# Performance work log

Measured on AMD Instinct MI355X. Metric: run time of the kernel, lower is better.

## Reference

```python
import math, functools
import jax, jax.numpy as jnp
from jax import lax
import numpy as np

D_MODEL = 2048
BATCH = 2
SEQ = 4096
DEPTH = 4
DEC_BATCH = 8
DEC_SEQ = 4
PAST_LEN = 16384

D_FF = 5504
EPS = 1e-6
N_BRANCH = 4
CONV_WIDTH = 3
W_CONV = 512
ATTN_GROUPS = ((128, 1), (512, 4), (2048, 16))
HEADS_PER_GROUP = 4
ATTN_HEAD_DIM = 64
N_ATTN_HEADS = HEADS_PER_GROUP * len(ATTN_GROUPS)
W_ATTN = N_ATTN_HEADS * ATTN_HEAD_DIM
ATTN_OUT = HEADS_PER_GROUP * ATTN_HEAD_DIM
GLA_HEADS = 4
GLA_DK = 64
GLA_DV = 128
GLA_LOW_RANK = 16
GLA_TAU = 16.0
GLA_CHUNK = 64
POOL_WINDOWS = (2, 4, 8, 16)
POOL_GROUP = 128
W_POOL = POOL_GROUP * len(POOL_WINDOWS)
POOL_HIST = max(POOL_WINDOWS) - 1
IN_SIZES = (W_CONV, W_CONV, W_CONV, W_ATTN, W_ATTN, W_ATTN,
            GLA_HEADS * GLA_DK, GLA_HEADS * GLA_DK, GLA_HEADS * GLA_DV, GLA_HEADS * GLA_DV,
            GLA_LOW_RANK, W_POOL, N_BRANCH * D_MODEL)
N_IN = sum(IN_SIZES)


def rmsnorm(x, g):
    xf = x.astype(jnp.float32)
    xf = xf * lax.rsqrt(jnp.mean(xf * xf, axis=-1, keepdims=True) + EPS)
    return xf.astype(x.dtype) * g


def swiglu(x, w_gate, w_up, w_down):
    return (jax.nn.silu(x @ w_gate) * (x @ w_up)) @ w_down


def alibi_slopes():
    i = jnp.arange(1, N_ATTN_HEADS + 1, dtype=jnp.float32)
    return jnp.exp2(-8.0 * i / N_ATTN_HEADS)


def short_conv(u, buf, w):
    T = u.shape[1]
    ext = jnp.concatenate([buf.astype(u.dtype), u], axis=1)
    z = ext[:, 0:T] * w[0]
    for i in range(1, CONV_WIDTH):
        z = z + ext[:, i:i + T] * w[i]
    return z, ext[:, T:]


def pool_mix(u, buf, pos0, w_grp, scale):
    B, T, _ = u.shape
    G = len(POOL_WINDOWS)
    ext = jnp.concatenate([buf.astype(u.dtype), u], axis=1)
    cs = jnp.cumsum(ext.astype(jnp.float32), axis=1)
    cs = jnp.pad(cs, ((0, 0), (1, 0), (0, 0))).reshape(B, POOL_HIST + T + 1, G, POOL_GROUP)
    pos = (pos0 + jnp.arange(T)).astype(jnp.float32)
    hi = cs[:, POOL_HIST + 1:]
    means = []
    for g, w in enumerate(POOL_WINDOWS):
        lo = cs[:, POOL_HIST + 1 - w: POOL_HIST + 1 - w + T, g]
        cnt = jnp.minimum(float(w), pos + 1.0)
        means.append((hi[:, :, g] - lo) / cnt[None, :, None])
    d = jnp.stack(means, axis=2) - u.reshape(B, T, G, POOL_GROUP).astype(jnp.float32)
    y = jnp.einsum('btgc,gcd->btgd', d.astype(u.dtype), w_grp).reshape(B, T, W_POOL) * scale
    return y, ext[:, T:]


def dilated_attn_prompt(q, k, v, slopes, window, dil):
    B, S, H, E = q.shape
    nk = window // dil
    M = S // dil
    nb = -(-M // nk)
    Mp = nb * nk

    def sub(a):
        a = a.reshape(B, M, dil, H, E).transpose(0, 2, 1, 3, 4)
        a = jnp.pad(a, ((0, 0), (0, 0), (0, Mp - M), (0, 0), (0, 0)))
        return a.reshape(B, dil, nb, nk, H, E)

    def with_prev(a):
        prev = jnp.pad(a, ((0, 0), (0, 0), (1, 0), (0, 0), (0, 0), (0, 0)))[:, :, :-1]
        return jnp.concatenate([prev, a], axis=3)

    qb = sub(q)
    kb = with_prev(sub(k))
    vb = with_prev(sub(v))
    s = jnp.einsum('brnqhe,brnkhe->brnhqk', qb, kb).astype(jnp.float32) / math.sqrt(E)
    qi = jnp.arange(nk)[:, None]
    ki = jnp.arange(2 * nk)[None, :]
    dist = qi - ki + nk
    key_sub = jnp.arange(nb)[:, None, None] * nk + ki[None] - nk
    valid = (dist >= 0) & (dist <= nk) & (key_sub >= 0)
    s = s - slopes[:, None, None] * (dist * dil).astype(jnp.float32)
    s = jnp.where(valid[:, None], s, -jnp.inf)
    m = jnp.max(s, axis=-1, keepdims=True)
    p = jnp.exp(s - m)
    l = jnp.sum(p, axis=-1, keepdims=True)
    o = jnp.einsum('brnhqk,brnkhe->brnhqe', p, vb.astype(jnp.float32)) / l
    lse = (m + jnp.log(l))[..., 0]

    def unsub(a):
        a = jnp.moveaxis(a, 3, 4)
        a = a.reshape((B, dil, Mp) + a.shape[4:])[:, :, :M]
        return jnp.moveaxis(a, 1, 2).reshape((B, S) + a.shape[3:])

    return unsub(o), unsub(lse)


def dilated_attn_sample(q, k_all, v_all, slopes, window, dil):
    B, T, H, E = q.shape
    L = k_all.shape[1] - T
    nk = window // dil
    steps = jnp.arange(nk + 1)
    idx = L + jnp.arange(T)[:, None] - steps[None, :] * dil
    valid = idx >= 0
    idx = jnp.maximum(idx, 0)
    kk = k_all[:, idx]
    vv = v_all[:, idx]
    s = jnp.einsum('bthe,btkhe->bthk', q, kk).astype(jnp.float32) / math.sqrt(E)
    s = s - slopes[:, None] * (steps * dil).astype(jnp.float32)[None, :]
    s = jnp.where(valid[:, None, :], s, -jnp.inf)
    m = jnp.max(s, axis=-1, keepdims=True)
    p = jnp.exp(s - m)
    l = jnp.sum(p, axis=-1, keepdims=True)
    o = jnp.einsum('bthk,btkhe->bthe', p, vv.astype(jnp.float32)) / l
    lse = (m + jnp.log(l))[..., 0]
    return o, lse


def merge_groups(outs, lses):
    w = jax.nn.softmax(jnp.stack(lses, 0), axis=0)
    o = jnp.sum(w[..., None] * jnp.stack(outs, 0), axis=0)
    return o.reshape(o.shape[:2] + (-1,))


def attend_prompt(q, k, v, slopes):
    outs, lses, bufs = [], [], []
    for g, (window, dil) in enumerate(ATTN_GROUPS):
        hs = slice(g * HEADS_PER_GROUP, (g + 1) * HEADS_PER_GROUP)
        o, lse = dilated_attn_prompt(q[:, :, hs], k[:, :, hs], v[:, :, hs], slopes[hs], window, dil)
        outs.append(o)
        lses.append(lse)
        n_keep = min(window, q.shape[1])
        bufs.append(jnp.stack([k[:, -n_keep:, hs], v[:, -n_keep:, hs]], axis=2))
    return merge_groups(outs, lses).astype(q.dtype), bufs


def attend_sample(q, k, v, slopes, caches):
    outs, lses, bufs = [], [], []
    for g, (window, dil) in enumerate(ATTN_GROUPS):
        hs = slice(g * HEADS_PER_GROUP, (g + 1) * HEADS_PER_GROUP)
        buf = caches[g]
        L = buf.shape[1]
        k_all = jnp.concatenate([buf[:, :, 0].astype(k.dtype), k[:, :, hs]], axis=1)
        v_all = jnp.concatenate([buf[:, :, 1].astype(v.dtype), v[:, :, hs]], axis=1)
        o, lse = dilated_attn_sample(q[:, :, hs], k_all, v_all, slopes[hs], window, dil)
        outs.append(o)
        lses.append(lse)
        bufs.append(jnp.stack([k_all[:, -L:], v_all[:, -L:]], axis=2))
    return merge_groups(outs, lses).astype(q.dtype), bufs


def gla_chunked(q, k, v, log_a, S0):
    B, T, H, K = q.shape
    V = v.shape[-1]
    C = min(GLA_CHUNK, T)
    n = -(-T // C)
    Tp = n * C

    def blocks(a):
        a = jnp.pad(a.astype(jnp.float32), ((0, 0), (0, Tp - T), (0, 0), (0, 0)))
        return a.reshape(B, n, C, H, a.shape[-1]).transpose(1, 0, 3, 2, 4)

    qf, kf, vf = blocks(q), blocks(k), blocks(v)
    b = jnp.cumsum(blocks(log_a), axis=3)
    b_last = b[:, :, :, -1:]
    q_t = qf * jnp.exp(b)
    k_t = kf * jnp.exp(-b)
    k_end = kf * jnp.exp(b_last - b)
    mask = jnp.tril(jnp.ones((C, C), dtype=bool))
    A = jnp.where(mask, jnp.einsum('nbhtk,nbhsk->nbhts', q_t, k_t), 0.0)
    o_intra = jnp.einsum('nbhts,nbhsv->nbhtv', A, vf)
    dS = jnp.einsum('nbhsk,nbhsv->nbhkv', k_end, vf)
    decay = jnp.exp(b_last[:, :, :, 0])

    def step(S, inp):
        dec, d = inp
        return dec[..., None] * S + d, S

    S_fin, S_prev = lax.scan(step, S0.astype(jnp.float32), (decay, dS))
    o = o_intra + jnp.einsum('nbhtk,nbhkv->nbhtv', q_t, S_prev)
    o = o.transpose(1, 0, 3, 2, 4).reshape(B, Tp, H, V)[:, :T]
    return o.astype(q.dtype), S_fin.astype(S0.dtype)


def token_mix(xn, p, conv_buf, pool_buf, gla_state, pos0, attend):
    B, T, _ = xn.shape
    split_at = np.cumsum(IN_SIZES)[:-1].tolist()
    (c_b, c_c, c_h, a_q, a_k, a_v, g_q, g_k, g_v, g_r, g_lr, pool_in, gate_in) = jnp.split(
        xn @ p['w_in'], split_at, axis=-1)
    z, conv_new = short_conv(c_c * c_h, conv_buf, p['conv_w'])
    y_a = c_b * z
    hd = (B, T, N_ATTN_HEADS, ATTN_HEAD_DIM)
    q = rmsnorm(a_q.reshape(hd), p['q_gain'])
    k = rmsnorm(a_k.reshape(hd), p['k_gain'])
    y_b, win_new = attend(q, k, a_v.reshape(hd))
    gq = g_q.reshape(B, T, GLA_HEADS, GLA_DK) * (GLA_DK ** -0.5)
    gk = g_k.reshape(B, T, GLA_HEADS, GLA_DK)
    gv = g_v.reshape(B, T, GLA_HEADS, GLA_DV)
    log_a = jax.nn.log_sigmoid((g_lr @ p['gla_w_a2'] + p['gla_b_a']).astype(jnp.float32)) / GLA_TAU
    o, gla_new = gla_chunked(gq, gk, gv, log_a.reshape(B, T, GLA_HEADS, GLA_DK), gla_state)
    y_c = rmsnorm(o, p['gla_norm']).reshape(B, T, GLA_HEADS * GLA_DV) * jax.nn.silu(g_r)
    y_d, pool_new = pool_mix(pool_in, pool_buf, pos0, p['pool_w'], p['pool_scale'])
    gates = jax.nn.sigmoid(gate_in.reshape(B, T, N_BRANCH, D_MODEL))
    merged = (gates[:, :, 0] * (y_a @ p['up_a']) + gates[:, :, 1] * (y_b @ p['up_b'])
              + gates[:, :, 2] * (y_c @ p['up_c']) + gates[:, :, 3] * (y_d @ p['up_d']))
    return merged @ p['w_out'], (conv_new, win_new, gla_new, pool_new)


def decoder_layer(x, p, conv_buf, pool_buf, gla_state, pos0, attend):
    x = x + 0.5 * swiglu(rmsnorm(x, p['n_ff1']), p['ff1_gate'], p['ff1_up'], p['ff1_down'])
    mix, new_state = token_mix(rmsnorm(x, p['n_mix']), p, conv_buf, pool_buf, gla_state, pos0, attend)
    x = x + mix
    x = x + 0.5 * swiglu(rmsnorm(x, p['n_ff2']), p['ff2_gate'], p['ff2_up'], p['ff2_down'])
    return x, new_state


def setup_inputs(seed: int = 0) -> dict:
    key = jax.random.key(seed)
    keys = iter(jax.random.split(key, 40))

    def nrm(shape, scale=1.0):
        return jax.random.normal(next(keys), shape, jnp.float32) * scale

    def gain(shape):
        return 1.0 + 0.02 * jax.random.normal(next(keys), shape, jnp.float32)

    d = {}
    d['x_prompt'] = nrm((BATCH, SEQ, D_MODEL))
    d['x_sample'] = nrm((DEC_BATCH, DEC_SEQ, D_MODEL))
    d['state_conv'] = nrm((DEPTH, DEC_BATCH, CONV_WIDTH - 1, W_CONV))
    for window, _ in ATTN_GROUPS:
        d['cache_w%d_kv' % window] = nrm((DEPTH, DEC_BATCH, min(window, PAST_LEN), 2, HEADS_PER_GROUP, ATTN_HEAD_DIM))
    d['state_gla'] = nrm((DEPTH, DEC_BATCH, GLA_HEADS, GLA_DK, GLA_DV))
# ... rest of the reference not shown
```

## Files before the change

kernel.hip:

```cpp
#include <hip/hip_runtime.h>
#include <cstdio>
#include <cstdint>
#include <cstring>
#ifndef PROBE_DUP
#define PROBE_DUP 0
#endif
namespace pg8 {
#define PG8_LAS __attribute__((address_space(3)))
typedef unsigned short bf16_t;
typedef short bf16x8 __attribute__((ext_vector_type(8)));
typedef float f32x4 __attribute__((ext_vector_type(4)));
typedef unsigned u32x4 __attribute__((ext_vector_type(4)));
constexpr int BM = 256, BK = 64, HALF = 128, HTB = HALF * BK * 2  , STAGE_BYTES = 8 * HTB, NXCD = 8, WGM = 8;

__host__ __device__ __forceinline__ int lds_byte(int r, int c) { const int st = (r >> 4) * 2 + (c >> 5), rr = r & 15, cc = c & 31, ob = rr * 64 + cc * 2; return st * 1024 + (ob ^ (((ob >> 9) & 1) << 5)); }
__host__ __device__ __forceinline__ void stage_rc(int b, int& R, int& C) { const int st = b / 1024, sb = b % 1024, swz = sb ^ (((sb >> 9) & 1) << 5); R = (st >> 1) * 16 + swz / 64; C = (st & 1) * 32 + (swz % 64) / 2; }
__host__ __device__ __forceinline__ int perm32(int rho) { const int n = rho >> 4, i = rho & 15; return 8 * (i >> 2) + 4 * n + (i & 3); }

struct Unit { int pm, pn, ri; };
struct Gemm { const bf16_t* A; const bf16_t* Bt; int M, N, K; };

struct StaticOrder {
    int nM, nN, nwg, G, c, rep;
    __host__ __device__ void init(int M, int N, int G_, int c_, int rep_ = 1) { nM = M / BM; nN = N / BM; nwg = nM * nN; G = G_; c = c_; rep = rep_; }
// ... 185 lines not shown
constexpr int YK = 1792, YO_A = 0, YO_B = 512, YO_C = 768, YO_D = 1280;
constexpr size_t WS_YCAT = WS_GATE + (size_t)MPAD * 8192 * 2;
constexpr size_t WS_AO = WS_YCAT + (size_t)MPAD * YK * 2;
constexpr size_t WS_LSE = WS_AO + (size_t)MPAD * 768 * 4;
constexpr size_t WS_DS = WS_LSE + (size_t)MPAD * 12 * 4;
constexpr size_t WS_DEC = WS_DS + (size_t)8 * 64 * 64 * 128 * 4;
constexpr size_t WS_SP = WS_DEC + (size_t)8 * 64 * 64 * 4;
constexpr size_t WS_PM = WS_SP + (size_t)8 * 64 * 64 * 128 * 2;
constexpr size_t WS_MRG = WS_PM + (size_t)(MPAD - MP) * DM * 4;
constexpr size_t WS_W = WS_MRG + SZ_ROW2K_BF;
constexpr size_t WE_GU1 = 0;
constexpr size_t WE_D1 = WE_GU1 + (size_t)NGU * DM;
constexpr size_t WE_IN = WE_D1 + (size_t)DM * DFF;
constexpr size_t WE_UPCAT = WE_IN + (size_t)NWIN * DM;
constexpr size_t WE_OUT = WE_UPCAT + (size_t)DM * YK;
constexpr size_t WE_GU2 = WE_OUT + (size_t)DM * DM;
constexpr size_t WE_D2 = WE_GU2 + (size_t)NGU * DM;
constexpr size_t WE_LAYER = WE_D2 + (size_t)DM * DFF;
static_assert(WE_LAYER == 104857600, "layer weights");
constexpr size_t WS_END = WS_W + (size_t)DEPTH * WE_LAYER * 2;
static_assert(WS_X % 256 == 0 && WS_W % 256 == 0 && WS_LSE % 256 == 0 && WS_DS % 256 == 0, "alignment");

constexpr int CW_BAR = 4096;
constexpr size_t CTL_SS = 65536;
constexpr float SS_FIX = 16777216.0f;
static_assert(CTL_SS + 12 * (size_t)MPAD * 8 <= CTL_ZERO_BYTES, "SS fits the zeroed control region");

constexpr int RING_OFF = 0, RING_BYTES = 131072;
constexpr int LDSCTL_OFF = RING_BYTES, MISC_OFF = LDSCTL_OFF + 320;
constexpr int LDS_BYTES = 147456;

#define GAS __attribute__((address_space(1)))
#define LAS __attribute__((address_space(3)))
typedef unsigned short bf16;
typedef unsigned u32x4 __attribute__((ext_vector_type(4)));
typedef unsigned u32x2 __attribute__((ext_vector_type(2)));
typedef float f32x4 __attribute__((ext_vector_type(4)));
typedef float f32x2 __attribute__((ext_vector_type(2)));
typedef short bf16x8 __attribute__((ext_vector_type(8)));
typedef short s16x4 __attribute__((ext_vector_type(4)));
#define LDS_WAIT() asm volatile("s_waitcnt lgkmcnt(0)" ::: "memory")
#define VM_WAIT() asm volatile("s_waitcnt vmcnt(0)" ::: "memory")
__device__ __forceinline__ unsigned f2bf(float f) { unsigned u = __builtin_bit_cast(unsigned, f); return (u + 0x7fffu + ((u >> 16) & 1u)) >> 16; }
__device__ __forceinline__ unsigned pk2(float lo, float hi) { return f2bf(lo) | (f2bf(hi) << 16); }
__device__ __forceinline__ float bflo(unsigned w) { return __builtin_bit_cast(float, w << 16); }
__device__ __forceinline__ float bfhi(unsigned w) { return __builtin_bit_cast(float, w & 0xffff0000u); }
__device__ __forceinline__ float bf2f(bf16 b) { return __builtin_bit_cast(float, ((unsigned)b) << 16); }
__device__ __forceinline__ u32x4 pk8(f32x4 a, f32x4 b) { u32x4 w; w.x = pk2(a[0], a[1]); w.y = pk2(a[2], a[3]); w.z = pk2(b[0], b[1]); w.w = pk2(b[2], b[3]); return w; }
__device__ __forceinline__ void unpk8(u32x4 w, float (&f)[8]) { f[0] = bflo(w.x); f[1] = bfhi(w.x); f[2] = bflo(w.y); f[3] = bfhi(w.y); f[4] = bflo(w.z); f[5] = bfhi(w.z); f[6] = bflo(w.w); f[7] = bfhi(w.w); }
__device__ __forceinline__ float sigmoidf_(float x) { return __builtin_amdgcn_rcpf(1.0f + __expf(-x)); }
__device__ __forceinline__ float siluf_(float x) { return x * sigmoidf_(x); }
__device__ __forceinline__ float shx(float v, int m, int lane) { return __builtin_bit_cast(float, __builtin_amdgcn_ds_bpermute((lane ^ m) << 2, __builtin_bit_cast(int, v))); }
__device__ __forceinline__ float rdl(float v, int j) { return __builtin_bit_cast(float, __builtin_amdgcn_readlane(__builtin_bit_cast(int, v), j)); }
__device__ __forceinline__ float wave_sum(float v, int lane) {
#pragma unroll
    for (int o = 1; o < 64; o <<= 1) v += shx(v, o, lane);
    return v;
}
__device__ __forceinline__ float wave_max(float v, int lane) {
#pragma unroll
    for (int o = 1; o < 64; o <<= 1) v = fmaxf(v, shx(v, o, lane));
    return v;
}
__device__ __forceinline__ int win_of(int gi) { return 128 << (2 * gi); }
__device__ __forceinline__ int dil_of(int gi) { return 1 << (2 * gi); }
__device__ __forceinline__ int offw_p(int gi) { return gi == 0 ? OFF_W128_P : (gi == 1 ? OFF_W512_P : OFF_W2048_P); }
// ... 40 lines not shown
    asm volatile("s_waitcnt vmcnt(0)" ::: "memory");
    __syncthreads();
    if (tid == 0) {
        unsigned* bar = b.bar;
        __builtin_amdgcn_s_waitcnt(0);
        unsigned nloc = b.st[0], nx = b.st[1];
        if (nloc == 0u) { xcd_barrier_complete(bar, b.x, nloc, nx); b.st[0] = nloc; b.st[1] = nx; }
        const unsigned old = xb_add(&bar[XB_XSUB(b.x)], 1u);
        const unsigned gen = old / nloc;
        if (old + 1u == (gen + 1u) * nloc) {
            __builtin_amdgcn_fence(__ATOMIC_RELEASE, "agent");
            asm volatile("s_waitcnt vmcnt(0)" ::: "memory");
            const unsigned og = xb_add(&bar[XB_TOP], 1u);
            const unsigned tg = og / nx;
            if (og + 1u == (tg + 1u) * nx) xb_add(&bar[XB_TOPGEN], 1u);
            else XB_SPIN(xb_ld(&bar[XB_TOPGEN]) == tg, bar);
            __builtin_amdgcn_fence(__ATOMIC_ACQUIRE, "agent");
            xb_add(&bar[XB_XGEN(b.x)], 1u);
            asm volatile("s_waitcnt vmcnt(0)" ::: "memory");
        } else {
            XB_SPIN(xb_ld(&bar[XB_XGEN(b.x)]) == gen, bar);
            __builtin_amdgcn_fence(__ATOMIC_ACQUIRE, "agent");
            asm volatile("s_waitcnt vmcnt(0)" ::: "memory");
        }
    }
    __syncthreads();
}

constexpr int PT_OFF = LDSCTL_OFF;
constexpr int PT_OUT = 31, PT_WS = 32;
__device__ __forceinline__ const float* ldp(LAS unsigned char* lds, int i) {
    const unsigned long long v = *(volatile LAS unsigned long long*)(lds + PT_OFF + 8 * i);
    const unsigned lo = __builtin_amdgcn_readfirstlane((unsigned)v), hi = __builtin_amdgcn_readfirstlane((unsigned)(v >> 32));
    return (const float*)(((unsigned long long)hi << 32) | lo);
}

typedef f32x4 (&AccRef)[2][2][4][2];

__device__ __forceinline__ void row_decode(int row, int& kind, int& b, int& t) {
    if (row < MP) { kind = 0; b = row >> 12; t = row & 4095; }
    else if (row < MR) { kind = 1; b = (row - MP) >> 2; t = (row - MP) & 3; }
    else { kind = 2; b = 0; t = 0; }
}


#ifndef EPI_NT
#define EPI_NT 0
#endif
#if EPI_NT
#define EPI_ST(ptr, val) __builtin_nontemporal_store((val), (ptr))
#else
#define EPI_ST(ptr, val) (*(ptr) = (val))
#endif
typedef _Float16 h16x4 __attribute__((ext_vector_type(4)));
typedef _Float16 h16x8 __attribute__((ext_vector_type(8)));
constexpr size_t RAT_STRIDE = (size_t)MPAD * DM;

template <bool SK> __device__ __forceinline__ void scale_rows_rstd(AccRef acc, const unsigned long long* ss, int row0) {
#pragma unroll
    for (int ai = 0; ai < (SK ? 1 : 2); ++ai)
#pragma unroll
        for (int m = 0; m < (SK ? 2 : 4); ++m) {
            const float r = rsqrtf((float)ss[row0 + ai * 128 + m * 16] * (1.0f / (SS_FIX * DM)) + EPS);
#pragma unroll
            for (int bj = 0; bj < 2; ++bj)
#pragma unroll
                for (int n = 0; n < 2; ++n) acc[ai][bj][m][n] *= r;
// ... 424 lines not shown
                const h16x8 r0 = *(const h16x8*)R, r1 = *(const h16x8*)(R + RAT_STRIDE), r2 = *(const h16x8*)(R + 2 * RAT_STRIDE), r3 = *(const h16x8*)(R + 3 * RAT_STRIDE);
                f32x4 o[2];
#pragma unroll
                for (int n = 0; n < 2; ++n) {
                    const int ti = bj * 4 + m * 2 + n;
                    const f32x4 pa = red[(0 * 8 + ti) * 64 + lane] + red[(1 * 8 + ti) * 64 + lane], pb = red[(2 * 8 + ti) * 64 + lane];
                    const f32x4 pc = red[(3 * 8 + ti) * 64 + lane] + red[(4 * 8 + ti) * 64 + lane], pd = red[(5 * 8 + ti) * 64 + lane] + red[(6 * 8 + ti) * 64 + lane];
#pragma unroll
                    for (int j = 0; j < 4; ++j) {
                        const float e3 = (float)r3[4 * n + j], e2 = (float)r2[4 * n + j] * e3, e1 = (float)r1[4 * n + j] * e2, e0 = (float)r0[4 * n + j] * e1;
                        o[n][j] = (e0 * pa[j] + e1 * pb[j]) + (e2 * pc[j] + e3 * pd[j]);
                    }
                }
                *(u32x4*)(MRG + (size_t)row * DM + col0 + bj * 128) = pk8(o[0], o[1]);
            }
        }
    }
    __syncthreads();
}

constexpr int IT_GU = 344 * 32, IT_D = 64 * 86, IT_IN = 448 * 32, IT_UPA = 64 * 8, IT_UPB = 64 * 4, IT_UPC = 64 * 8, IT_UPD = 64 * 8, IT_OUT = 64 * 32;
constexpr int IT_LAYER = 2 * IT_GU + 2 * IT_D + IT_IN + IT_UPA + IT_UPB + IT_UPC + IT_UPD + IT_OUT;
static_assert(IT_LAYER == 51200, "items per layer");

constexpr int PB_LAYER = 2 * 43 * 32 + 2 * 8 * 86 + 56 * 32 + 8 * 8 + 8 * 4 + 8 * 8 + 8 * 8 + 8 * 32;
static_assert(PB_LAYER == 6400, "blocks per layer");
constexpr int PB_P = 265;
constexpr int PB_PW_OFF = 69632;
struct BDesc { const float* src; const float* gain; bf16* dst; int ldw, K, kind, perm, aux0, aux1, aux2; };

__device__ __forceinline__ void pblk_decode(LAS unsigned char* lds, bf16* WB, int blk, int wave, int lane, BDesc& D) {
    const int l = blk / PB_LAYER; int r = blk % PB_LAYER;
    const int g = lane >> 3, c4 = lane & 7, bj = g >> 2, wc = g & 3;
    bf16* wl = WB + (size_t)l * WE_LAYER;
    const float* W; const float* gn = nullptr; int ldw, S0, k0, K, T, kind = 0, perm = 0, aux0 = 0, yo = 0; size_t woff;
    if (r < 2 * 1376) {
        const int f = r / 1376; r -= f * 1376; T = r % 43; const int kb = r / 43;
        const float* Wg = ldp(lds, f ? 28 : 9); const float* Wu = ldp(lds, f ? 29 : 10);
        W = (bj ? Wu : Wg) + (size_t)l * DM * DFF; ldw = DFF; S0 = 128 * T + 32 * wc; k0 = 64 * kb; K = DM; perm = 1; woff = f ? WE_GU2 : WE_GU1; gn = ldp(lds, f ? 27 : 8) + (size_t)l * DM;
    } else if ((r -= 2 * 1376) < 2 * 688) {
        const int f = r / 688; r -= f * 688; T = r % 8; const int kb = r / 8;
        W = ldp(lds, f ? 30 : 11) + (size_t)l * DFF * DM; ldw = DM; S0 = 256 * T + 32 * g; k0 = 64 * kb; K = DFF; perm = 1; woff = f ? WE_D2 : WE_D1;
    } else if ((r -= 2 * 688) < 1792) {
        T = r % 56; const int kb = r / 56, pn = T;
        W = ldp(lds, 13) + (size_t)l * DM * N_IN; ldw = N_IN; k0 = 64 * kb; K = DM; perm = 1; woff = WE_IN; gn = ldp(lds, 12) + (size_t)l * DM;
        if (pn == T_Z) { kind = 1; S0 = C_LR; }
        else if (pn < T_CB) S0 = (bj ? C_CH : C_CC) + 128 * pn + 32 * wc;
        else if (pn < T_Q) S0 = C_CB + 256 * (pn - T_CB) + 32 * g;
        else if (pn < T_K) S0 = C_AQ + 256 * (pn - T_Q) + 64 * wc + 32 * bj;
        else if (pn < T_V) S0 = C_AK + 256 * (pn - T_K) + 64 * wc + 32 * bj;
        else if (pn < T_GQ) S0 = C_AV + 256 * (pn - T_V) + 32 * g;
        else if (pn == T_GQ) S0 = C_GQ + 32 * g;
        else if (pn == T_GK) S0 = C_GK + 32 * g;
        else if (pn < T_GR) S0 = C_GV + 256 * (pn - T_GV) + 32 * g;
        else if (pn < T_Z) S0 = C_GR + 256 * (pn - T_GR) + 32 * g;
        else if (pn < T_GATE) S0 = C_PIN + 256 * (pn - T_PIN) + 32 * g;
        else { S0 = C_GATE + (2 * bj + (c4 >> 2)) * 2048 + 64 * (pn - T_GATE) + 16 * wc + 4 * (c4 & 3) - 4 * c4; perm = 0; }
    } else if ((r -= 1792) < 64) { T = r % 8; const int kb = r / 8; W = ldp(lds, 22) + (size_t)l * 512 * DM; ldw = DM; S0 = 256 * T + 32 * g; k0 = 64 * kb; K = YK; perm = 1; woff = WE_UPCAT; yo = YO_A; }
    else if ((r -= 64) < 32) { T = r % 8; const int kb = r / 8; W = ldp(lds, 23) + (size_t)l * 256 * DM; ldw = DM; S0 = 256 * T + 32 * g; k0 = 64 * kb; K = YK; perm = 1; woff = WE_UPCAT; yo = YO_B; }
    else if ((r -= 32) < 64) { T = r % 8; const int kb = r / 8; W = ldp(lds, 24) + (size_t)l * 512 * DM; ldw = DM; S0 = 256 * T + 32 * g; k0 = 64 * kb; K = YK; perm = 1; woff = WE_UPCAT; yo = YO_C; }
    else if ((r -= 64) < 64) { T = r % 8; const int kb = r / 8; W = ldp(lds, 25) + (size_t)l * 512 * DM; ldw = DM; S0 = 256 * T; k0 = 64 * kb; K = YK; perm = 1; woff = WE_UPCAT; yo = YO_D; kind = 2; aux0 = kb; }
    else { r -= 64; T = r % 8; const int kb = r / 8; W = ldp(lds, 26) + (size_t)l * DM * DM; ldw = DM; S0 = 256 * T + 32 * g; k0 = 64 * kb; K = DM; perm = 1; woff = WE_OUT; }
    if (kind == 0) D.src = W + (size_t)(k0 + 8 * wave) * ldw + S0 + 4 * c4;
    else D.src = W + (size_t)k0 * ldw + S0;
    D.gain = gn ? gn + k0 + 8 * wave : nullptr;
    D.dst = wl + woff + ((size_t)T * (K >> 6) + ((yo + k0) >> 6)) * 16384; D.ldw = ldw; D.K = K; D.kind = kind; D.perm = perm; D.aux0 = aux0; D.aux1 = l; D.aux2 = 0;
}
__device__ __forceinline__ void pblk_load(const BDesc& D, f32x4 (&v)[8]) {
    if (D.kind != 0) return;
#pragma unroll
    for (int i = 0; i < 8; ++i) v[i] = __builtin_nontemporal_load((const f32x4*)(D.src + (size_t)i * D.ldw));
}
template <int MODE = 0>
__device__ __forceinline__ void pblk_writeout(LAS unsigned char* lds, bf16* dst, int K, int perm, int tid) {
    LAS float* tile = (LAS float*)(lds + RING_OFF);
    const int lane = tid & 63, wave = tid >> 6;
    LDS_WAIT(); __builtin_amdgcn_s_barrier(); asm volatile("" ::: "memory");
    const int c = lane & 7;
#pragma unroll
    for (int j = 0; j < 4; ++j) {
        const int rho = (lane >> 3) + 8 * j; const int cc = perm ? pg8::perm32(rho) : rho;
        const LAS float* s = tile + (8 * c) * PB_P + 33 * wave + cc;
        u32x4 o; o.x = pk2(s[0 * PB_P], s[1 * PB_P]); o.y = pk2(s[2 * PB_P], s[3 * PB_P]); o.z = pk2(s[4 * PB_P], s[5 * PB_P]); o.w = pk2(s[6 * PB_P], s[7 * PB_P]);
        if (MODE == 0) *(u32x4*)((char*)dst + (wave >> 2) * 16384 + pg8::lds_byte(32 * (wave & 3) + rho, 8 * c)) = o; else asm volatile("" :: "v"(o));
    }
    LDS_WAIT(); __builtin_amdgcn_s_barrier(); asm volatile("" ::: "memory");
}
template <int MODE = 0>
__device__ __forceinline__ void pblk_finish(LAS unsigned char* lds, const BDesc& D, const f32x4 (&v)[8], int tid) {
    if (D.kind != 0) return;
    if (MODE == 2) { _Pragma("unroll") for (int i = 0; i < 8; ++i) asm volatile("" :: "v"(v[i])); return; }
    LAS float* tile = (LAS float*)(lds + RING_OFF);
    const int lane = tid & 63, wave = tid >> 6;
    const int g = lane >> 3, c4 = lane & 7;
#pragma unroll
    for (int i = 0; i < 8; ++i) { const float gk = D.gain ? D.gain[i] : 1.0f; LAS float* s = tile + (8 * wave + i) * PB_P + 33 * g + 4 * c4; s[0] = v[i][0] * gk; s[1] = v[i][1] * gk; s[2] = v[i][2] * gk; s[3] = v[i][3] * gk; }
    pblk_writeout<MODE>(lds, D.dst, D.K, D.perm, tid);
}
__device__ __forceinline__ void prologue_specials(LAS unsigned char* lds, bf16* WB, int bid, int G, int tid) {
    LAS float* tile = (LAS float*)(lds + RING_OFF);
#pragma unroll 1
    for (int s = bid; s < DEPTH * 96; s += G) {
        const int l = s / 96, r = s % 96;
        bf16* wl = WB + (size_t)l * WE_LAYER;
        if (r < 32) {
            const int kb = r;
            const float* A2 = ldp(lds, 17) + (size_t)l * 16 * 256; const float* gmix = ldp(lds, 12) + (size_t)l * DM;
            const float* Wk = ldp(lds, 13) + (size_t)l * DM * N_IN + (size_t)(64 * kb) * N_IN + C_LR;
            const int c = tid & 255, half = tid >> 8;
            float w2[16];
#pragma unroll
            for (int q = 0; q < 16; ++q) w2[q] = A2[q * 256 + c];
#pragma unroll 4
            for (int i = 0; i < 32; ++i) {
                const int kk = 32 * half + i;
                const f32x4* a = (const f32x4*)(Wk + (size_t)kk * N_IN);
                float sum = 0.f;
#pragma unroll
                for (int q = 0; q < 4; ++q) { const f32x4 av = a[q]; sum += av[0] * w2[4 * q] + av[1] * w2[4 * q + 1] + av[2] * w2[4 * q + 2] + av[3] * w2[4 * q + 3]; }
                tile[kk * PB_P + 33 * (c >> 5) + (c & 31)] = sum * gmix[64 * kb + kk];
            }
            pblk_writeout(lds, wl + WE_IN + ((size_t)T_Z * (DM / 64) + kb) * 16384, DM, 1, tid);
        } else {
            const int q = r - 32, T = q % 8, kb = q / 8, gg = kb >> 1, i0 = (kb & 1) * 64;
            LAS float* pw = (LAS float*)(lds + PB_PW_OFF);
            { const f32x4* src = (const f32x4*)(ldp(lds, 20) + ((size_t)l * 4 + gg) * 128 * 128 + (size_t)i0 * 128);
              for (int e = tid; e < 64 * 32; e += NTHR) ((LAS f32x4*)pw)[e] = src[e]; }
            LDS_WAIT(); __builtin_amdgcn_s_barrier(); asm volatile("" ::: "memory");
            const int n = tid & 255, half = tid >> 8;
            const float* SC = ldp(lds, 21) + (size_t)l * 512 + gg * 128;
            const float* UD = ldp(lds, 25) + (size_t)l * 512 * DM + (size_t)(gg * 128) * DM + 256 * T + n;
            float a[32];
#pragma unroll
            for (int j = 0; j < 32; ++j) a[j] = 0.f;
#pragma unroll 2
            for (int c = 0; c < 128; ++c) {
                const float uv = UD[(size_t)c * DM] * SC[c];
#pragma unroll
                for (int j = 0; j < 32; ++j) a[j] += pw[(32 * half + j) * 128 + c] * uv;
            }
#pragma unroll
            for (int j = 0; j < 32; ++j) tile[(32 * half + j) * PB_P + 33 * (n >> 5) + (n & 31)] = a[j];
            pblk_writeout(lds, wl + WE_UPCAT + ((size_t)T * (YK / 64) + YO_D / 64 + kb) * 16384, YK, 1, tid);
        }
    }
}
constexpr int DEFER_WG0 = 96, DEFER_WGS = 160, DEFER_PER_WG = 7, DEFER_N = DEFER_WGS * DEFER_PER_WG;
__device__ __forceinline__ bool pblk_deferred(int blk) {
    const int l = blk / PB_LAYER, r = blk % PB_LAYER;
    if (r < 1376) return l >= 1 && r < DEFER_N;
    if (r < 2 * 1376) return (r - 1376) < DEFER_N;
    return false;
}
#define PB_STEP(CUR, VCUR, NXT2, VNXT2) { const int nx2 = idx + 2 * stride; \
        if (nx2 < count) { pblk_decode(lds, WB, first + nx2, wave, lane, NXT2); if (skip_deferred && pblk_deferred(first + nx2)) NXT2.kind = 3; pblk_load(NXT2, VNXT2); } \
        pblk_finish<MODE>(lds, CUR, VCUR, tid); \
        if (idx + stride >= count) break; idx += stride; }
template <int MODE = 0>
__device__ __forceinline__ void prologue_blocks(LAS unsigned char* lds, bf16* WB, int first, int count, int start, int stride, int tid, bool skip_deferred) {
    const int lane = tid & 63, wave = __builtin_amdgcn_readfirstlane(tid >> 6);
    BDesc A, B, C; f32x4 va[8], vb[8], vc[8];
    int idx = start;
    if (idx >= count) return;
    pblk_decode(lds, WB, first + idx, wave, lane, A); if (skip_deferred && pblk_deferred(first + idx)) A.kind = 3; pblk_load(A, va);
    B.kind = 3;
    if (idx + stride < count) { pblk_decode(lds, WB, first + idx + stride, wave, lane, B); if (skip_deferred && pblk_deferred(first + idx + stride)) B.kind = 3; pblk_load(B, vb); }
#pragma unroll 1
    for (;;) {
        PB_STEP(A, va, C, vc)
        PB_STEP(B, vb, A, va)
        PB_STEP(C, vc, B, vb)
    }
}
#undef PB_STEP

__device__ __forceinline__ void x_init_pass(const float* xp, const float* xs, bf16* XB, unsigned long long* ss0, int gw, int NGW, int lane) {
    for (int row = gw; row < MPAD; row += NGW) {
        u32x2* o = (u32x2*)(XB + (size_t)row * DM) + lane;
        if (row >= MR) {
#pragma unroll
            for (int j = 0; j < 8; ++j) { u32x2 z; z.x = 0u; z.y = 0u; o[64 * j] = z; }
            continue;
        }
        const f32x4* xr = (const f32x4*)(row < MP ? xp + (size_t)row * DM : xs + (size_t)(row - MP) * DM) + lane;
        float ss = 0.f;
#pragma unroll
        for (int j = 0; j < 8; ++j) { const f32x4 v = xr[64 * j]; u32x2 w; w.x = pk2(v[0], v[1]); w.y = pk2(v[2], v[3]); o[64 * j] = w;
            const float a0 = bflo(w.x), a1 = bfhi(w.x), a2 = bflo(w.y), a3 = bfhi(w.y); ss += (a0 * a0 + a1 * a1) + (a2 * a2 + a3 * a3); }
        ss = wave_sum(ss, lane);
        if (lane == 0) ss0[row] = (unsigned long long)(ss * SS_FIX + 0.5f);
    }
}

constexpr int CC_N0 = DEPTH * NB_S * (128 - TS) * 128, CC_N1 = DEPTH * NB_S * (512 - TS) * 128, CC_N2 = DEPTH * NB_S * (2048 - TS) * 128, CACHE_COPY_N = CC_N0 + CC_N1 + CC_N2;
__device__ __forceinline__ void cache_copy_range(const float* c128, const float* c512, const float* c2048, float* out, int i0, int i1, int t, int nt) {
    for (int i = i0 + t; i < i1; i += nt) {
        int ii = i, gi = 0;
        if (ii >= CC_N0) { ii -= CC_N0; gi = 1; if (ii >= CC_N1) { ii -= CC_N1; gi = 2; } }
        const int W = win_of(gi), per = (W - TS) * 128, lb = ii / per, j = ii - lb * per;
        const f32x4* src = (const f32x4*)(gi == 0 ? c128 : (gi == 1 ? c512 : c2048)); f32x4* dst = (f32x4*)(out + offw_s(gi));
        __builtin_nontemporal_store(__builtin_nontemporal_load(src + (size_t)lb * W * 128 + TS * 128 + j), dst + (size_t)lb * W * 128 + j);
    }
}

__device__ __forceinline__ s16x4 ds_tr16(const LAS unsigned char* p) { return __builtin_amdgcn_ds_read_tr16_b64_v4i16((LAS s16x4*)p); }
__device__ __forceinline__ bf16x8 cat4(s16x4 a, s16x4 b) { bf16x8 r; r[0] = a[0]; r[1] = a[1]; r[2] = a[2]; r[3] = a[3]; r[4] = b[0]; r[5] = b[1]; r[6] = b[2]; r[7] = b[3]; return r; }
__device__ __forceinline__ bf16x8 pk8v(f32x4 a, f32x4 b) { const u32x4 w = pk8(a, b); return __builtin_bit_cast(bf16x8, w); }
// ... 373 lines not shown
        }
        __syncthreads();
    }
    float* so = out + OFF_GLA_S + (((size_t)(layer * NB_S + b) * 4 + h) * 64 + 16 * kq) * 128 + dv;
#pragma unroll
    for (int i = 0; i < 16; ++i) so[(size_t)i * 128] = S[i];
}

constexpr int PH_PER_LAYER = 13, NPH = 1 + DEPTH * PH_PER_LAYER;
#define RM(bit) (1 + ((PROBE_DUP >> (bit)) & 1))
#define REP(bit) for (int rep_ = 0; rep_ < 1 + ((PROBE_DUP >> (bit)) & 1); ++rep_)
#ifndef PROBE_SP2
#define PROBE_SP2 true
#endif
#ifndef PROBE_ALIGN_GU
#define PROBE_ALIGN_GU true
#endif
#ifndef PROBE_ALIGN_RES
#define PROBE_ALIGN_RES true
#endif
#ifndef PROBE_ALIGN_WIN
#define PROBE_ALIGN_WIN true
#endif
#ifndef MK_UNROLL_LAYERS
#define MK_UNROLL_LAYERS 1
#endif
#ifndef MK_PER_PHASE
#define MK_PER_PHASE 0
#endif

struct Args { const float* in[31]; float* out; unsigned char* ws; int ph_lo, ph_hi; };
static_assert(sizeof(Args) == 31 * 8 + 8 + 8 + 8, "Args has no padding");

__device__ __forceinline__ unsigned char* launder(unsigned char* p) { asm volatile("" : "+s"(p)); return p; }
__device__ __forceinline__ int opq_v(int x) { asm volatile("" : "+v"(x)); return x; }
__device__ __forceinline__ int opq_s(int x) { asm volatile("" : "+s"(x)); return x; }

#define IN(k) (lo <= (k) && (k) < hi)
#define SEAM(k) do { if (IN((k) + 1)) { XcdBarrier bar_; bar_.bar = (unsigned*)(WSP() + WS_CTL) + CW_BAR; bar_.x = xb_xcc_id(); bar_.st = (volatile LAS unsigned*)(lds + MISC_OFF) + 8; REP(13) xcd_barrier(bar_, tid); } } while (0)
#define GW (bid * NWAVES + wave)
#define NGW (G * NWAVES)
#define GT (bid * NTHR + tid)
#define NGT (G * NTHR)
#define WSP() launder((unsigned char*)ldp(lds, PT_WS))
#define IDS() const int wave = opq_s(wave0), lane = (int)__builtin_amdgcn_mbcnt_hi(~0u, __builtin_amdgcn_mbcnt_lo(~0u, (unsigned)opq_v(0))), tid = wave * 64 + lane, G = opq_s(G0), bid = opq_s(bid0); (void)lane; (void)wave; (void)G; (void)bid
struct Ctx { LAS unsigned char* lds; int tid0, wave0, G0, bid0, lo, hi; };
#define CTX_LOCALS() LAS unsigned char* lds = c.lds; const int tid0 = c.tid0, wave0 = c.wave0, G0 = c.G0, bid0 = c.bid0, lo = c.lo, hi = c.hi; (void)lds; (void)tid0; (void)wave0; (void)G0; (void)bid0; (void)lo; (void)hi

__device__ __forceinline__ void ff_part(const Ctx c, const int l, const int f) {
    CTX_LOCALS();
    const int pb = 1 + l * PH_PER_LAYER;
    const int fb = pb + (f ? 10 : 0);
    if (IN(fb + 1)) {
        { IDS(); unsigned char* ws = WSP(); const bf16* wl = (const bf16*)(ws + WS_W) + (size_t)l * WE_LAYER;
          pg8::Gemm g{(const bf16*)(ws + WS_XN), wl + (f ? WE_GU2 : WE_GU1), MP, NGU, DM}; pg8::StaticOrder S; S.init(MP, NGU, G, bid, RM(4));
          EpiSwiGLU E{ws, 3 * l + (f ? 2 : 0)};
          pg8::gemm_phase<EpiSwiGLU, pg8::StaticOrder, PROBE_ALIGN_GU, PROBE_SP2>(lds + RING_OFF, g, S, E, tid); }
        { IDS(); unsigned char* ws = WSP(); const bf16* wl = (const bf16*)(ws + WS_W) + (size_t)l * WE_LAYER; EpiSwiGLU E{ws, 3 * l + (f ? 2 : 0)};
          for (int su = G - 1 - bid; su < RM(9) * (NGU / 64); su += G) skinny_unit<EpiSwiGLU>(lds + RING_OFF, (const bf16*)(ws + WS_XN), wl + (f ? WE_GU2 : WE_GU1), DM, su % (NGU / 64), E, tid); }
        { IDS(); unsigned char* ws = WSP();
          const int dfirst = (f == 0) ? l * PB_LAYER + 1376 : (l + 1) * PB_LAYER;
          if (G == 256 && bid >= DEFER_WG0 && (f == 0 || l < DEPTH - 1)) prologue_blocks(lds, (bf16*)(ws + WS_W), dfirst, DEFER_N, bid - DEFER_WG0, DEFER_WGS, tid, false);
          { const int slot = 2 * l + f; const int c0 = (int)((long)CACHE_COPY_N * slot / 10), c1 = (slot == 7) ? CACHE_COPY_N : (int)((long)CACHE_COPY_N * (slot + 1) / 10);
            if (G == 256) { if (bid >= DEFER_WG0) cache_copy_range(ldp(lds, 3), ldp(lds, 4), ldp(lds, 5), (float*)ldp(lds, PT_OUT), c0, c1, (bid - DEFER_WG0) * NTHR + tid, DEFER_WGS * NTHR); }
            else cache_copy_range(ldp(lds, 3), ldp(lds, 4), ldp(lds, 5), (float*)ldp(lds, PT_OUT), c0, c1, GT, NGT); } }
        IDS();
        SEAM(fb + 1);
// ... 151 lines not shown
```

Before: 7.279 ms.

## Restructure weight-prologue block pipeline to skip special blocks and prefetch gains

The weight-conversion prologue now filters deferred and special blocks (T_Z and pool-D blocks) out of the pipelined loop before decoding, instead of decoding and then marking them no-op. Gain vectors are loaded alongside the weights as vector loads rather than read per element in the finish step. Weight pointers are cast to the global address space so the compiler can emit global rather than flat loads, and the number of deferred blocks per workgroup rises from 7 to 9. The aim is to cut wasted pipeline slots and scalar gain loads in the prologue, at the cost of more control logic and registers, plus a dummy load when the loop runs out of blocks.

```diff
diff --git a/kernel.hip b/kernel.hip
--- a/kernel.hip
+++ b/kernel.hip
@@ -241,6 +241,7 @@
 
 #define GAS __attribute__((address_space(1)))
 #define LAS __attribute__((address_space(3)))
+#define GAS __attribute__((address_space(1)))
 typedef unsigned short bf16;
 typedef unsigned u32x4 __attribute__((ext_vector_type(4)));
 typedef unsigned u32x2 __attribute__((ext_vector_type(2)));
@@ -347,7 +348,7 @@
 __device__ __forceinline__ const float* ldp(LAS unsigned char* lds, int i) {
     const unsigned long long v = *(volatile LAS unsigned long long*)(lds + PT_OFF + 8 * i);
     const unsigned lo = __builtin_amdgcn_readfirstlane((unsigned)v), hi = __builtin_amdgcn_readfirstlane((unsigned)(v >> 32));
-    return (const float*)(((unsigned long long)hi << 32) | lo);
+    return (const float*)(const GAS float*)(((unsigned long long)hi << 32) | lo);
 }
 
 typedef f32x4 (&AccRef)[2][2][4][2];
@@ -838,20 +839,17 @@
 __device__ __forceinline__ void pblk_decode(LAS unsigned char* lds, bf16* WB, int blk, int wave, int lane, BDesc& D) {
     const int l = blk / PB_LAYER; int r = blk % PB_LAYER;
     const int g = lane >> 3, c4 = lane & 7, bj = g >> 2, wc = g & 3;
-    bf16* wl = WB + (size_t)l * WE_LAYER;
-    const float* W; const float* gn = nullptr; int ldw, S0, k0, K, T, kind = 0, perm = 0, aux0 = 0, yo = 0; size_t woff;
+    int wi, wi2, gi = -1, ldw, S0, k0, K, T, perm = 1, yo = 0; size_t wofs, woff;
     if (r < 2 * 1376) {
         const int f = r / 1376; r -= f * 1376; T = r % 43; const int kb = r / 43;
-        const float* Wg = ldp(lds, f ? 28 : 9); const float* Wu = ldp(lds, f ? 29 : 10);
-        W = (bj ? Wu : Wg) + (size_t)l * DM * DFF; ldw = DFF; S0 = 128 * T + 32 * wc; k0 = 64 * kb; K = DM; perm = 1; woff = f ? WE_GU2 : WE_GU1; gn = ldp(lds, f ? 27 : 8) + (size_t)l * DM;
+        wi = f ? 28 : 9; wi2 = f ? 29 : 10; wofs = (size_t)l * DM * DFF; ldw = DFF; S0 = 128 * T + 32 * wc; k0 = 64 * kb; K = DM; woff = f ? WE_GU2 : WE_GU1; gi = f ? 27 : 8;
     } else if ((r -= 2 * 1376) < 2 * 688) {
         const int f = r / 688; r -= f * 688; T = r % 8; const int kb = r / 8;
-        W = ldp(lds, f ? 30 : 11) + (size_t)l * DFF * DM; ldw = DM; S0 = 256 * T + 32 * g; k0 = 64 * kb; K = DFF; perm = 1; woff = f ? WE_D2 : WE_D1;
+        wi = wi2 = f ? 30 : 11; wofs = (size_t)l * DFF * DM; ldw = DM; S0 = 256 * T + 32 * g; k0 = 64 * kb; K = DFF; woff = f ? WE_D2 : WE_D1;
     } else if ((r -= 2 * 688) < 1792) {
         T = r % 56; const int kb = r / 56, pn = T;
-        W = ldp(lds, 13) + (size_t)l * DM * N_IN; ldw = N_IN; k0 = 64 * kb; K = DM; perm = 1; woff = WE_IN; gn = ldp(lds, 12) + (size_t)l * DM;
-        if (pn == T_Z) { kind = 1; S0 = C_LR; }
-        else if (pn < T_CB) S0 = (bj ? C_CH : C_CC) + 128 * pn + 32 * wc;
+        wi = wi2 = 13; wofs = (size_t)l * DM * N_IN; ldw = N_IN; k0 = 64 * kb; K = DM; woff = WE_IN; gi = 12;
+        if (pn < T_CB) S0 = (bj ? C_CH : C_CC) + 128 * pn + 32 * wc;
         else if (pn < T_Q) S0 = C_CB + 256 * (pn - T_CB) + 32 * g;
         else if (pn < T_K) S0 = C_AQ + 256 * (pn - T_Q) + 64 * wc + 32 * bj;
         else if (pn < T_V) S0 = C_AK + 256 * (pn - T_K) + 64 * wc + 32 * bj;
@@ -860,22 +858,27 @@
         else if (pn == T_GK) S0 = C_GK + 32 * g;
         else if (pn < T_GR) S0 = C_GV + 256 * (pn - T_GV) + 32 * g;
         else if (pn < T_Z) S0 = C_GR + 256 * (pn - T_GR) + 32 * g;
+        else if (pn == T_Z) S0 = C_LR;
         else if (pn < T_GATE) S0 = C_PIN + 256 * (pn - T_PIN) + 32 * g;
         else { S0 = C_GATE + (2 * bj + (c4 >> 2)) * 2048 + 64 * (pn - T_GATE) + 16 * wc + 4 * (c4 & 3) - 4 * c4; perm = 0; }
-    } else if ((r -= 1792) < 64) { T = r % 8; const int kb = r / 8; W = ldp(lds, 22) + (size_t)l * 512 * DM; ldw = DM; S0 = 256 * T + 32 * g; k0 = 64 * kb; K = YK; perm = 1; woff = WE_UPCAT; yo = YO_A; }
-    else if ((r -= 64) < 32) { T = r % 8; const int kb = r / 8; W = ldp(lds, 23) + (size_t)l * 256 * DM; ldw = DM; S0 = 256 * T + 32 * g; k0 = 64 * kb; K = YK; perm = 1; woff = WE_UPCAT; yo = YO_B; }
-    else if ((r -= 32) < 64) { T = r % 8; const int kb = r / 8; W = ldp(lds, 24) + (size_t)l * 512 * DM; ldw = DM; S0 = 256 * T + 32 * g; k0 = 64 * kb; K = YK; perm = 1; woff = WE_UPCAT; yo = YO_C; }
-    else if ((r -= 64) < 64) { T = r % 8; const int kb = r / 8; W = ldp(lds, 25) + (size_t)l * 512 * DM; ldw = DM; S0 = 256 * T; k0 = 64 * kb; K = YK; perm = 1; woff = WE_UPCAT; yo = YO_D; kind = 2; aux0 = kb; }
-    else { r -= 64; T = r % 8; const int kb = r / 8; W = ldp(lds, 26) + (size_t)l * DM * DM; ldw = DM; S0 = 256 * T + 32 * g; k0 = 64 * kb; K = DM; perm = 1; woff = WE_OUT; }
-    if (kind == 0) D.src = W + (size_t)(k0 + 8 * wave) * ldw + S0 + 4 * c4;
-    else D.src = W + (size_t)k0 * ldw + S0;
-    D.gain = gn ? gn + k0 + 8 * wave : nullptr;
-    D.dst = wl + woff + ((size_t)T * (K >> 6) + ((yo + k0) >> 6)) * 16384; D.ldw = ldw; D.K = K; D.kind = kind; D.perm = perm; D.aux0 = aux0; D.aux1 = l; D.aux2 = 0;
-}
-__device__ __forceinline__ void pblk_load(const BDesc& D, f32x4 (&v)[8]) {
-    if (D.kind != 0) return;
+    } else {
+        r -= 1792; K = YK; woff = WE_UPCAT; ldw = DM; int kb;
+        if (r < 64) { T = r % 8; kb = r / 8; wi = 22; wofs = (size_t)l * 512 * DM; yo = YO_A; }
+        else if ((r -= 64) < 32) { T = r % 8; kb = r / 8; wi = 23; wofs = (size_t)l * 256 * DM; yo = YO_B; }
+        else if ((r -= 32) < 64) { T = r % 8; kb = r / 8; wi = 24; wofs = (size_t)l * 512 * DM; yo = YO_C; }
+        else if ((r -= 64) < 64) { T = r % 8; kb = r / 8; wi = 25; wofs = (size_t)l * 512 * DM; yo = YO_D; }
+        else { r -= 64; T = r % 8; kb = r / 8; wi = 26; wofs = (size_t)l * DM * DM; K = DM; woff = WE_OUT; }
+        wi2 = wi; S0 = 256 * T + 32 * g; k0 = 64 * kb;
+    }
+    const float* W0 = ldp(lds, wi); const float* W1 = ldp(lds, wi2); const float* gbase = ldp(lds, gi >= 0 ? gi : 8);
+    D.src = (bj ? W1 : W0) + wofs + (size_t)(k0 + 8 * wave) * ldw + S0 + 4 * c4;
+    D.gain = gi >= 0 ? gbase + (size_t)l * DM + k0 + 8 * wave : gbase;
+    D.dst = WB + (size_t)l * WE_LAYER + woff + ((size_t)T * (K >> 6) + ((yo + k0) >> 6)) * 16384; D.ldw = ldw; D.K = K; D.kind = 0; D.perm = perm; D.aux0 = 0; D.aux1 = l; D.aux2 = gi >= 0;
+}
+__device__ __forceinline__ void pblk_load(const BDesc& D, f32x4 (&v)[8], f32x4 (&gv)[2]) {
 #pragma unroll
     for (int i = 0; i < 8; ++i) v[i] = __builtin_nontemporal_load((const f32x4*)(D.src + (size_t)i * D.ldw));
+    gv[0] = *(const f32x4*)D.gain; gv[1] = *(const f32x4*)(D.gain + 4);
 }
 template <int MODE = 0>
 __device__ __forceinline__ void pblk_writeout(LAS unsigned char* lds, bf16* dst, int K, int perm, int tid) {
@@ -893,14 +896,14 @@
     LDS_WAIT(); __builtin_amdgcn_s_barrier(); asm volatile("" ::: "memory");
 }
 template <int MODE = 0>
-__device__ __forceinline__ void pblk_finish(LAS unsigned char* lds, const BDesc& D, const f32x4 (&v)[8], int tid) {
-    if (D.kind != 0) return;
+__device__ __forceinline__ void pblk_finish(LAS unsigned char* lds, const BDesc& D, const f32x4 (&v)[8], const f32x4 (&gv)[2], int tid) {
     if (MODE == 2) { _Pragma("unroll") for (int i = 0; i < 8; ++i) asm volatile("" :: "v"(v[i])); return; }
+    f32x4 g0 = gv[0], g1 = gv[1]; asm volatile("" : "+v"(g0), "+v"(g1) :: "memory");
     LAS float* tile = (LAS float*)(lds + RING_OFF);
     const int lane = tid & 63, wave = tid >> 6;
     const int g = lane >> 3, c4 = lane & 7;
 #pragma unroll
-    for (int i = 0; i < 8; ++i) { const float gk = D.gain ? D.gain[i] : 1.0f; LAS float* s = tile + (8 * wave + i) * PB_P + 33 * g + 4 * c4; s[0] = v[i][0] * gk; s[1] = v[i][1] * gk; s[2] = v[i][2] * gk; s[3] = v[i][3] * gk; }
+    for (int i = 0; i < 8; ++i) { const float gk = D.aux2 ? (i < 4 ? g0[i & 3] : g1[i & 3]) : 1.0f; LAS float* s = tile + (8 * wave + i) * PB_P + 33 * g + 4 * c4; s[0] = v[i][0] * gk; s[1] = v[i][1] * gk; s[2] = v[i][2] * gk; s[3] = v[i][3] * gk; }
     pblk_writeout<MODE>(lds, D.dst, D.K, D.perm, tid);
 }
 __device__ __forceinline__ void prologue_specials(LAS unsigned char* lds, bf16* WB, int bid, int G, int tid) {
@@ -951,34 +954,45 @@
         }
     }
 }
-constexpr int DEFER_WG0 = 96, DEFER_WGS = 160, DEFER_PER_WG = 7, DEFER_N = DEFER_WGS * DEFER_PER_WG;
+constexpr int DEFER_WG0 = 96, DEFER_WGS = 160, DEFER_PER_WG = 9, DEFER_N = (DEFER_WGS * DEFER_PER_WG < 1376) ? DEFER_WGS * DEFER_PER_WG : 1376;
 __device__ __forceinline__ bool pblk_deferred(int blk) {
     const int l = blk / PB_LAYER, r = blk % PB_LAYER;
     if (r < 1376) return l >= 1 && r < DEFER_N;
     if (r < 2 * 1376) return (r - 1376) < DEFER_N;
     return false;
 }
-#define PB_STEP(CUR, VCUR, NXT2, VNXT2) { const int nx2 = idx + 2 * stride; \
-        if (nx2 < count) { pblk_decode(lds, WB, first + nx2, wave, lane, NXT2); if (skip_deferred && pblk_deferred(first + nx2)) NXT2.kind = 3; pblk_load(NXT2, VNXT2); } \
-        pblk_finish<MODE>(lds, CUR, VCUR, tid); \
-        if (idx + stride >= count) break; idx += stride; }
+__device__ __forceinline__ bool pblk_special(int blk) {
+    int r = blk % PB_LAYER - (2 * 1376 + 2 * 688);
+    if (r < 0) return false;
+    if (r < 1792) return (r % 56) == T_Z;
+    r -= 1792 + 64 + 32 + 64; return r >= 0 && r < 64;
+}
+#define PB_NEXT(I) { while (cand < count && ((skip_deferred && pblk_deferred(first + cand)) || pblk_special(first + cand))) cand += stride; I = cand < count ? cand : -1; cand += stride; }
+#define PB_LOAD(D, V, GV, I) { pblk_decode(lds, WB, first + ((I) >= 0 ? (I) : i0), wave, lane, D); if ((I) < 0) { D.src = dummy; D.ldw = 0; } pblk_load(D, V, GV); }
+#define PB_STEP(CUR, VCUR, GCUR, INEXT, NXT2, VNXT2, GNXT2, INXT2) { PB_NEXT(INXT2); \
+        PB_LOAD(NXT2, VNXT2, GNXT2, INXT2) \
+        pblk_finish<MODE>(lds, CUR, VCUR, GCUR, tid); \
+        if (INEXT < 0) break; }
 template <int MODE = 0>
 __device__ __forceinline__ void prologue_blocks(LAS unsigned char* lds, bf16* WB, int first, int count, int start, int stride, int tid, bool skip_deferred) {
     const int lane = tid & 63, wave = __builtin_amdgcn_readfirstlane(tid >> 6);
-    BDesc A, B, C; f32x4 va[8], vb[8], vc[8];
-    int idx = start;
-    if (idx >= count) return;
-    pblk_decode(lds, WB, first + idx, wave, lane, A); if (skip_deferred && pblk_deferred(first + idx)) A.kind = 3; pblk_load(A, va);
-    B.kind = 3;
-    if (idx + stride < count) { pblk_decode(lds, WB, first + idx + stride, wave, lane, B); if (skip_deferred && pblk_deferred(first + idx + stride)) B.kind = 3; pblk_load(B, vb); }
+    BDesc A, B, C; f32x4 va[8], vb[8], vc[8], ga[2], gb[2], gc[2];
+    int cand = start, ia, ib, ic;
+    PB_NEXT(ia); if (ia < 0) return;
+    const int i0 = ia; const float* dummy = ldp(lds, 8) + 4 * lane;
+    PB_LOAD(A, va, ga, ia)
+    PB_NEXT(ib);
+    PB_LOAD(B, vb, gb, ib)
 #pragma unroll 1
     for (;;) {
-        PB_STEP(A, va, C, vc)
-        PB_STEP(B, vb, A, va)
-        PB_STEP(C, vc, B, vb)
+        PB_STEP(A, va, ga, ib, C, vc, gc, ic)
+        PB_STEP(B, vb, gb, ic, A, va, ga, ia)
+        PB_STEP(C, vc, gc, ia, B, vb, gb, ib)
     }
 }
 #undef PB_STEP
+#undef PB_LOAD
+#undef PB_NEXT
 
 __device__ __forceinline__ void x_init_pass(const float* xp, const float* xs, bf16* XB, unsigned long long* ss0, int gw, int NGW, int lane) {
     for (int row = gw; row < MPAD; row += NGW) {
@@ -1418,7 +1432,7 @@
 struct Args { const float* in[31]; float* out; unsigned char* ws; int ph_lo, ph_hi; };
 static_assert(sizeof(Args) == 31 * 8 + 8 + 8 + 8, "Args has no padding");
 
-__device__ __forceinline__ unsigned char* launder(unsigned char* p) { asm volatile("" : "+s"(p)); return p; }
+__device__ __forceinline__ unsigned char* launder(unsigned char* p) { unsigned long long v = (unsigned long long)p; asm volatile("" : "+s"(v)); return (unsigned char*)(GAS unsigned char*)v; }
 __device__ __forceinline__ int opq_v(int x) { asm volatile("" : "+v"(x)); return x; }
 __device__ __forceinline__ int opq_s(int x) { asm volatile("" : "+s"(x)); return x; }
 
```

After: 7.211 ms. No clear change (-0.9%).
